# Kernel tuning notes

Hardware: AMD Instinct MI355X
Metric: run time of the kernel (lower is better)

Reference implementation:

```python
"""Hybrid bidirectional encoder trunk: DEPTH post-norm DeepNorm layers.

Token-mixing sub-layer: one combined input projection whose output columns are
partitioned into three parallel head groups that all read the same input:
  * Hyena order-2 gated long convolution (512 channels, 8 groups x 64): centred
    width-3 short conv on (v, x1, x2), bidirectional implicit filters of length
    SEQ from a Sin-FFN over sinusoidal position features times an exponential
    decay window, applied by FFT with zero padding to 2L;
  * differential attention (4 heads, q/k halves of dim 64, values of dim 128,
    rotary theta=10000 on the full q/k head dim, learned lambda, per-head RMS
    sub-norm, swept over 128-query blocks);
  * memory cross-attention (4 heads of dim 128) into 256 memory tokens.
Group outputs are concatenated (1536) and mapped by one output projection:
  x <- LayerNorm(alpha * x + mix(x)).
Channel sub-layer: gated MLP with a centred width-3 depthwise conv between the
up-projection and the SiLU gate:  x <- LayerNorm(alpha * x + ffn(x)).

Inputs: x (BATCH, SEQ, D_MODEL), mem (BATCH, 256, D_MODEL), per-layer weights
stacked on a leading DEPTH axis.  Output: (BATCH, SEQ, D_MODEL).
"""
import math
import jax
import jax.numpy as jnp
from jax import lax

D_MODEL = 1024
BATCH = 16
SEQ = 2048
DEPTH = 1

MEM_TOKENS = 256
HYENA_WIDTH = 512
HYENA_ORDER = 2
FILTER_EMB = 33
FILTER_HIDDEN = 64
FILTER_OUT_SCALE = 0.1
HYENA_TARGET = 1e-2
HYENA_FAST_DECAY_PCT = 0.3
HYENA_SLOW_DECAY_PCT = 1.5
HYENA_MIN_DECAY = math.log(HYENA_TARGET) / HYENA_FAST_DECAY_PCT
HYENA_MAX_DECAY = math.log(HYENA_TARGET) / HYENA_SLOW_DECAY_PCT
DIFF_HEADS = 4
DIFF_HEAD_DIM = 64
DIFF_WIDTH = DIFF_HEADS * 2 * DIFF_HEAD_DIM
MEM_HEADS = 4
MEM_HEAD_DIM = 128
MEM_WIDTH = MEM_HEADS * MEM_HEAD_DIM
MIX_WIDTH = HYENA_WIDTH + DIFF_WIDTH + MEM_WIDTH
IN_WIDTH = 3 * HYENA_WIDTH + 3 * DIFF_WIDTH + MEM_WIDTH
D_FF = 2816
SHORT_CONV = 3
ROPE_THETA = 10000.0
Q_BLOCK = 128
LN_EPS = 1e-5
RMS_EPS = 1e-5
DEEPNORM_ALPHA = (2.0 * DEPTH) ** 0.25
DEEPNORM_BETA = (8.0 * DEPTH) ** -0.25


def layer_norm(x, g, b):
    xf = x.astype(jnp.float32)
    mu = jnp.mean(xf, axis=-1, keepdims=True)
    xc = xf - mu
    var = jnp.mean(xc * xc, axis=-1, keepdims=True)
    return (xc * lax.rsqrt(var + LN_EPS) * g.astype(jnp.float32) + b.astype(jnp.float32)).astype(x.dtype)


def dwconv3(x, w, b):
    xp = jnp.pad(x, ((0, 0), (1, 1), (0, 0)))
    return xp[:, :-2] * w[0] + xp[:, 1:-1] * w[1] + xp[:, 2:] * w[2] + b


def rope_tables(seq_len, dim):
    inv_freq = ROPE_THETA ** (-jnp.arange(0, dim, 2, dtype=jnp.float32) / dim)
    ang = jnp.arange(seq_len, dtype=jnp.float32)[:, None] * inv_freq[None, :]
    ang = jnp.concatenate([ang, ang], axis=-1)
    return jnp.cos(ang), jnp.sin(ang)


def apply_rope(t, cos, sin):
    half = t.shape[-1] // 2
    tf = t.astype(jnp.float32)
    rot = jnp.concatenate([-tf[..., half:], tf[..., :half]], axis=-1)
    return (tf * cos + rot * sin).astype(t.dtype)


def hyena_filter_spectrum(seq_len, w1, b1, freq, w2, b2, w3):
    '''rfft of the bidirectional implicit filters laid out on 2L points: (L+1, ORDER, C).'''
    f32 = jnp.float32
    t = jnp.linspace(0.0, 1.0, seq_len, dtype=f32)[:, None]
    bands = (FILTER_EMB - 1) // 2
    fr = jnp.linspace(1e-4, bands - 1, bands, dtype=f32)[None, :]
    w = 2.0 * math.pi * jnp.arange(seq_len, dtype=f32)[:, None] / seq_len
    z = jnp.concatenate([t, jnp.cos(fr * w), -jnp.sin(fr * w)], axis=-1)
    freq = freq.astype(f32)
    h = jnp.sin(freq * (z @ w1.astype(f32) + b1.astype(f32)))
    h = jnp.sin(freq * (h @ w2.astype(f32) + b2.astype(f32)))
    h = h @ w3.astype(f32)
    deltas = jnp.abs(jnp.linspace(HYENA_MIN_DECAY, HYENA_MAX_DECAY, HYENA_WIDTH, dtype=f32))
    decay = jnp.exp(-t * deltas[None, :])
    h = h.reshape(seq_len, HYENA_ORDER, 2, HYENA_WIDTH) * decay[:, None, None, :]
    h_fwd, h_bwd = h[:, :, 0], h[:, :, 1]
    k = jnp.concatenate([h_fwd, jnp.zeros_like(h_fwd[:1]), h_bwd[:0:-1]], axis=0)
    return jnp.fft.rfft(k, axis=0)


def fft_long_conv(z, k_f, bias):
    L = z.shape[1]
    z_f = jnp.fft.rfft(z, n=2 * L, axis=1)
    y = jnp.fft.irfft(z_f * k_f[None], n=2 * L, axis=1)[:, :L]
    return y + z * bias


def hyena_mixer(u, conv_w, conv_b, k_f, bias):
    u = dwconv3(u, conv_w, conv_b).astype(jnp.float32)
    v, x1, x2 = jnp.split(u, 3, axis=-1)
    bias = bias.astype(jnp.float32)
    z = x1 * fft_long_conv(v, k_f[:, 0], bias[0])
    z = x2 * fft_long_conv(z, k_f[:, 1], bias[1])
    return z


def diff_attention(q, k, v, lam_params, subln_g, lambda_init):
    B, S = q.shape[0], q.shape[1]
    d = DIFF_HEAD_DIM
    cos, sin = rope_tables(S, d)
    q = apply_rope(jnp.transpose(q, (0, 2, 3, 1, 4)), cos, sin)
    k = apply_rope(jnp.transpose(k, (0, 2, 3, 1, 4)), cos, sin)
    v = jnp.transpose(v, (0, 2, 1, 3))
    lp = lam_params.astype(jnp.float32)
    lam = jnp.exp(jnp.sum(lp[0] * lp[1])) - jnp.exp(jnp.sum(lp[2] * lp[3])) + lambda_init
    scale = d ** -0.5
    n_blk = S // Q_BLOCK
    q_blocks = jnp.moveaxis(q.reshape(B, DIFF_HEADS, 2, n_blk, Q_BLOCK, d), 3, 0)

    def attend(q_blk):
        s = jnp.einsum('bhcqd,bhckd->bhcqk', q_blk, k).astype(jnp.float32) * scale
        p = jax.nn.softmax(s, axis=-1)
        a = p[:, :, 0] - lam * p[:, :, 1]
        return jnp.einsum('bhqk,bhke->bhqe', a.astype(v.dtype), v)

    o = lax.map(attend, q_blocks)
    o = jnp.moveaxis(o, 0, 2).reshape(B, DIFF_HEADS, S, 2 * d)
    of = o.astype(jnp.float32)
    of = of * lax.rsqrt(jnp.mean(of * of, axis=-1, keepdims=True) + RMS_EPS)
    of = of * subln_g.astype(jnp.float32) * (1.0 - lambda_init)
    return jnp.transpose(of, (0, 2, 1, 3)).reshape(B, S, DIFF_WIDTH).astype(v.dtype)


def memory_attention(q, mem, w_kv):
    B, S = q.shape[0], q.shape[1]
    M = mem.shape[1]
    q = q.reshape(B, S, MEM_HEADS, MEM_HEAD_DIM)
    kv = mem @ w_kv
    k, v = jnp.split(kv, 2, axis=-1)
    k = k.reshape(B, M, MEM_HEADS, MEM_HEAD_DIM)
    v = v.reshape(B, M, MEM_HEADS, MEM_HEAD_DIM)
    s = jnp.einsum('bshd,bmhd->bhsm', q, k).astype(jnp.float32) * (MEM_HEAD_DIM ** -0.5)
    p = jax.nn.softmax(s, axis=-1)
    o = jnp.einsum('bhsm,bmhd->bshd', p.astype(v.dtype), v)
    return o.reshape(B, S, MEM_WIDTH)


def setup_inputs(seed: int = 0) -> dict:
    key = jax.random.key(seed)
    ks = jax.random.split(key, 24)
    f32 = jnp.float32

    def nrm(k, shape, scale):
        return jax.random.normal(k, shape, f32) * scale

    L = DEPTH
    return {
        'x': nrm(ks[0], (BATCH, SEQ, D_MODEL), 1.0),
        'mem': nrm(ks[1], (BATCH, MEM_TOKENS, D_MODEL), 1.0),
        'w_in': nrm(ks[2], (L, D_MODEL, IN_WIDTH), D_MODEL ** -0.5),
        'hy_conv_w': nrm(ks[3], (L, SHORT_CONV, 3 * HYENA_WIDTH), SHORT_CONV ** -0.5),
        'hy_conv_b': nrm(ks[4], (L, 3 * HYENA_WIDTH), 0.02),
        'hy_w1': nrm(ks[5], (L, FILTER_EMB, FILTER_HIDDEN), FILTER_EMB ** -0.5),
        'hy_b1': nrm(ks[6], (L, FILTER_HIDDEN), 0.1),
        'hy_freq': 1.0 + nrm(ks[7], (L, FILTER_HIDDEN), 0.1),
        'hy_w2': nrm(ks[8], (L, FILTER_HIDDEN, FILTER_HIDDEN), FILTER_HIDDEN ** -0.5),
        'hy_b2': nrm(ks[9], (L, FILTER_HIDDEN), 0.1),
        'hy_w3': nrm(ks[10], (L, FILTER_HIDDEN, 2 * HYENA_ORDER * HYENA_WIDTH), FILTER_OUT_SCALE * FILTER_HIDDEN ** -0.5),
        'hy_bias': nrm(ks[11], (L, HYENA_ORDER, HYENA_WIDTH), 0.5),
        'diff_lambda': nrm(ks[12], (L, 4, DIFF_HEAD_DIM), 0.1),
        'diff_subln_g': 1.0 + nrm(ks[13], (L, 2 * DIFF_HEAD_DIM), 0.02),
        'mem_w_kv': nrm(ks[14], (L, D_MODEL, 2 * MEM_WIDTH), D_MODEL ** -0.5),
        'w_out': nrm(ks[15], (L, MIX_WIDTH, D_MODEL), DEEPNORM_BETA * MIX_WIDTH ** -0.5),
        'ln1_g': 1.0 + nrm(ks[16], (L, D_MODEL), 0.02),
        'ln1_b': nrm(ks[17], (L, D_MODEL), 0.02),
        'ffn_w_up': nrm(ks[18], (L, D_MODEL, 2 * D_FF), D_MODEL ** -0.5),
        'ffn_conv_w': nrm(ks[19], (L, SHORT_CONV, 2 * D_FF), SHORT_CONV ** -0.5),
        'ffn_conv_b': nrm(ks[20], (L, 2 * D_FF), 0.02),
        'ffn_w_down': nrm(ks[21], (L, D_FF, D_MODEL), DEEPNORM_BETA * D_FF ** -0.5),
        'ln2_g': 1.0 + nrm(ks[22], (L, D_MODEL), 0.02),
        'ln2_b': nrm(ks[23], (L, D_MODEL), 0.02),
    }


def reference(x, mem, w_in, hy_conv_w, hy_conv_b, hy_w1, hy_b1, hy_freq, hy_w2, hy_b2, hy_w3,
              hy_bias, diff_lambda, diff_subln_g, mem_w_kv, w_out, ln1_g, ln1_b,
              ffn_w_up, ffn_conv_w, ffn_conv_b, ffn_w_down, ln2_g, ln2_b):
    B, S = x.shape[0], x.shape[1]
    s1 = 3 * HYENA_WIDTH
    s2 = s1 + DIFF_WIDTH
    s3 = s2 + DIFF_WIDTH
    s4 = s3 + DIFF_WIDTH
    for l in range(DEPTH):
        lambda_init = 0.8 - 0.6 * math.exp(-0.3 * l)
        proj = x @ w_in[l]
        hy_u, dq, dk, dv, mq = jnp.split(proj, [s1, s2, s3, s4], axis=-1)
        k_f = hyena_filter_spectrum(S, hy_w1[l], hy_b1[l], hy_freq[l], hy_w2[l], hy_b2[l], hy_w3[l])
        y_h = hyena_mixer(hy_u, hy_conv_w[l], hy_conv_b[l], k_f, hy_bias[l]).astype(x.dtype)
        y_d = diff_attention(dq.reshape(B, S, DIFF_HEADS, 2, DIFF_HEAD_DIM),
                             dk.reshape(B, S, DIFF_HEADS, 2, DIFF_HEAD_DIM),
                             dv.reshape(B, S, DIFF_HEADS, 2 * DIFF_HEAD_DIM),
                             diff_lambda[l], diff_subln_g[l], lambda_init)
        y_m = memory_attention(mq, mem, mem_w_kv[l])
        mix = jnp.concatenate([y_h, y_d, y_m], axis=-1) @ w_out[l]
        x = layer_norm(DEEPNORM_ALPHA * x + mix, ln1_g[l], ln1_b[l])
        h = dwconv3(x @ ffn_w_up[l], ffn_conv_w[l], ffn_conv_b[l])
        g, u = jnp.split(h, 2, axis=-1)
        y = (jax.nn.silu(g) * u) @ ffn_w_down[l]
        x = layer_norm(DEEPNORM_ALPHA * x + y, ln2_g[l], ln2_b[l])
    return x
```

## Files before the change

### kernel.hip

```cpp
#include <hip/hip_runtime.h>
#include <hip/hip_cooperative_groups.h>
#include <cstdio>
#include <cstdint>
namespace cg = cooperative_groups;
#define LAS __attribute__((address_space(3)))
namespace pg8 {
#define PG8_LAS __attribute__((address_space(3)))
typedef unsigned short bf16_t;
typedef short bf16x8 __attribute__((ext_vector_type(8)));
typedef float f32x4 __attribute__((ext_vector_type(4)));
typedef unsigned u32x4 __attribute__((ext_vector_type(4)));
constexpr int BM = 256, BK = 64, HALF = 128, HTB = HALF * BK * 2  , STAGE_BYTES = 8 * HTB, NXCD = 8, WGM = 8;

__host__ __device__ __forceinline__ int lds_byte(int r, int c) { const int st = (r >> 4) * 2 + (c >> 5), rr = r & 15, cc = c & 31, ob = rr * 64 + cc * 2; return st * 1024 + (ob ^ (((ob >> 9) & 1) << 5)); }
__host__ __device__ __forceinline__ void stage_rc(int b, int& R, int& C) { const int st = b / 1024, sb = b % 1024, swz = sb ^ (((sb >> 9) & 1) << 5); R = (st >> 1) * 16 + swz / 64; C = (st & 1) * 32 + (swz % 64) / 2; }
__host__ __device__ __forceinline__ int perm32(int rho) { const int n = rho >> 4, i = rho & 15; return 8 * (i >> 2) + 4 * n + (i & 3); }

struct Unit { int pm, pn; };
struct Gemm { const bf16_t* A; const bf16_t* Bt; int M, N, K; };

struct StaticOrder {
    int nM, nN, nwg, G, c;
    __host__ __device__ void init(int M, int N, int G_, int c_) { nM = M / BM; nN = N / BM; nwg = nM * nN; G = G_; c = c_; }
    __host__ __device__ bool next(int i, Unit& u) const {
// ... 112 lines not shown
                    for (int n = 0; n < 2; ++n) acc[a][b][m][n] = (f32x4){0.f, 0.f, 0.f, 0.f};
        cur = nxt; cA = nA; cB = nB; ++ui;
        if constexpr (ALIGN_EPI) { if (wr == 1) PG8_BAR; }
    }
    PG8_WAIT_V(0);
    if constexpr (!ALIGN_EPI) { if (wr == 0) PG8_BAR; }
    PG8_BAR;
    if constexpr (Epi::AFTER_DRAIN) { E.fused(acc, cur, wr, wc, fr, fq, lds, wid, lane); S.done(cur); }
#undef PG8_SA
#undef PG8_SB
#undef PG8_STAGE
#undef PG8_LDA
#undef PG8_LDB
#undef PG8_MMA
#undef PG8_WAIT_V
#undef PG8_WAIT_L
#undef PG8_BAR
#undef PG8_SCHED
}
}

using pg8::bf16_t; using pg8::bf16x8; using pg8::f32x4; using pg8::u32x4;
typedef float f32x16 __attribute__((ext_vector_type(16)));
typedef unsigned u32x2 __attribute__((ext_vector_type(2)));
typedef short bf16x4 __attribute__((ext_vector_type(4)));

constexpr int NB = 16, SEQ = 2048, DM = 1024, NT = NB * SEQ, MEMT = 256, NMT = NB * MEMT, HW = 512, INW = 3584, DFF = 2816, MIXW = 1536;
constexpr float ALPHA = 1.189207115002721f;
constexpr float LN_EPS = 1e-5f, RMS_EPS = 1e-5f;
constexpr int NTHR = 512, NWAVE = 8;
constexpr int LDS_BYTES = 151552;

constexpr size_t MiB = 1048576;
constexpr size_t WS_WALL = 0;
constexpr size_t WS_WKV  = 7 * MiB;
constexpr size_t WS_WOUT = 9 * MiB;
constexpr size_t WS_WUP  = 12 * MiB;
constexpr size_t WS_WDN  = 23 * MiB;
constexpr size_t WS_ROPE = 29 * MiB;
constexpr size_t WS_STAT = 29 * MiB + 524288;
constexpr size_t WS_XB   = 30 * MiB;
constexpr size_t WS_X1B  = 30 * MiB;
constexpr size_t WS_HTD  = 94 * MiB;
constexpr size_t WS_MEMB = 110 * MiB;
constexpr size_t WS_QKM  = 118 * MiB;
constexpr size_t WS_HT   = 214 * MiB;
constexpr size_t WS_KMEM = 342 * MiB;
constexpr size_t WS_VMT  = 346 * MiB;
constexpr size_t WS_KF   = 350 * MiB;
constexpr size_t WS_MIX  = 382 * MiB;
constexpr size_t WS_HH   = 96 * MiB;
constexpr size_t WS_ACT  = 272 * MiB;
constexpr size_t WS_BAR  = 478 * MiB;
constexpr size_t WS_END  = 478 * MiB + 65536;

__device__ __forceinline__ unsigned pk2(float lo, float hi) { unsigned r; asm volatile("v_cvt_pk_bf16_f32 %0, %1, %2" : "=v"(r) : "v"(lo), "v"(hi)); return r; }
__device__ __forceinline__ float bf2f(bf16_t v) { return __uint_as_float((unsigned)v << 16); }
__device__ __forceinline__ float lo2f(unsigned v) { return __uint_as_float(v << 16); }
__device__ __forceinline__ float hi2f(unsigned v) { return __uint_as_float(v & 0xffff0000u); }
#define LDS_WAIT() asm volatile("s_waitcnt lgkmcnt(0)" ::: "memory")

#ifndef FFT_HOST
#define FFT_FN __device__ __forceinline__
#define FFT_SYNC() __syncthreads()
typedef float cplx __attribute__((ext_vector_type(2)));
typedef LAS cplx* fftbuf_t;
FFT_FN float cos2pi(float r) { return __builtin_amdgcn_cosf(r); }
FFT_FN float sin2pi(float r) { return __builtin_amdgcn_sinf(r); }
#endif
FFT_FN cplx mk2(float x, float y) { cplx r; r.x = x; r.y = y; return r; }
FFT_FN cplx cadd(cplx a, cplx b) { return mk2(a.x + b.x, a.y + b.y); }
FFT_FN cplx csub(cplx a, cplx b) { return mk2(a.x - b.x, a.y - b.y); }
FFT_FN cplx cmul(cplx a, cplx b) { return mk2(a.x * b.x - a.y * b.y, a.x * b.y + a.y * b.x); }
template <bool INV> FFT_FN cplx muli(cplx a) { return INV ? mk2(-a.y, a.x) : mk2(a.y, -a.x); }
FFT_FN int padi(int i) { return i + (i >> 3); }

template <bool INV> FFT_FN void dft8(cplx (&v)[8]) {
    const float R = 0.70710678118654752f;
    const cplx a0 = cadd(v[0], v[4]), a1 = csub(v[0], v[4]), a2 = cadd(v[2], v[6]), a3 = muli<INV>(csub(v[2], v[6]));
    const cplx a4 = cadd(v[1], v[5]), a5 = csub(v[1], v[5]), a6 = cadd(v[3], v[7]), a7 = muli<INV>(csub(v[3], v[7]));
    const cplx b0 = cadd(a0, a2), b2 = csub(a0, a2), b1 = cadd(a1, a3), b3 = csub(a1, a3);
    const cplx b4 = cadd(a4, a6), b6 = muli<INV>(csub(a4, a6));
    const cplx t5 = cadd(a5, a7), t7 = csub(a5, a7);
    cplx b5, b7;
    if (!INV) { b5 = mk2((t5.x + t5.y) * R, (t5.y - t5.x) * R); b7 = mk2((t7.y - t7.x) * R, -(t7.x + t7.y) * R); }
    else      { b5 = mk2((t5.x - t5.y) * R, (t5.x + t5.y) * R); b7 = mk2(-(t7.x + t7.y) * R, (t7.x - t7.y) * R); }
    v[0] = cadd(b0, b4); v[4] = csub(b0, b4); v[1] = cadd(b1, b5); v[5] = csub(b1, b5);
    v[2] = cadd(b2, b6); v[6] = csub(b2, b6); v[3] = cadd(b3, b7); v[7] = csub(b3, b7);
}
template <int S, bool INV> FFT_FN void twid(cplx (&v)[8], int tid) {
    if (S > 1) {
        const int j = tid % S; const float rev = (float)j * (1.0f / (8.0f * S));
        const float c = cos2pi(rev), s = sin2pi(rev);
        const cplx w1 = mk2(c, INV ? s : -s);
        const cplx w2 = cmul(w1, w1), w3 = cmul(w2, w1), w4 = cmul(w2, w2), w5 = cmul(w4, w1), w6 = cmul(w4, w2), w7 = cmul(w4, w3);
        v[1] = cmul(v[1], w1); v[2] = cmul(v[2], w2); v[3] = cmul(v[3], w3); v[4] = cmul(v[4], w4);
        v[5] = cmul(v[5], w5); v[6] = cmul(v[6], w6); v[7] = cmul(v[7], w7);
    }
}
template <int S> FFT_FN void ld8(fftbuf_t X, int tid, cplx (&v)[8]) {
    const int base = (tid / S) * 8 * S + (tid % S);
#pragma unroll
    for (int k = 0; k < 8; ++k) v[k] = X[padi(base + S * k)];
}
template <int S> FFT_FN void st8(fftbuf_t X, int tid, const cplx (&v)[8]) {
    const int base = (tid / S) * 8 * S + (tid % S);
#pragma unroll
// ... 37 lines not shown
    ld8<8>(X, tid, v); twid<8, true>(v, tid); dft8<true>(v); st8<8>(X, tid, v); FFT_SYNC();
    ld8<64>(X, tid, v); twid<64, true>(v, tid); dft8<true>(v); st8<64>(X, tid, v); FFT_SYNC();
    ld8<512>(X, tid, v); twid<512, true>(v, tid); dft8<true>(v);
}
#endif

struct OneUnit { int pm, pn; bool on;
    __device__ __forceinline__ bool next(int i, pg8::Unit& u) const { if (!on || i > 0) return false; u.pm = pm; u.pn = pn; return true; }
    __device__ __forceinline__ void a_ready(const pg8::Unit&) const {}
    __device__ __forceinline__ void done(const pg8::Unit&) const {}
    __device__ __forceinline__ long a_off(const pg8::Unit& u, size_t tstep) const { return (long)((size_t)u.pm * tstep); }
    __device__ __forceinline__ int lda(int K) const { return K; }
    __device__ __forceinline__ size_t kstep_a() const { return 128; } };

struct EpiB {
    static constexpr bool PERM = true, AFTER_DRAIN = false;
    bf16_t* O; int ldc;
    __device__ __forceinline__ void operator()(const f32x4 (&acc)[2][2][4][2], const pg8::Unit& u, int wr, int wc, int fr, int fq) const {
        const int row0 = u.pm * 256 + wr * 64 + fr, col0 = u.pn * 256 + wc * 32 + 8 * fq;
#pragma unroll
        for (int ai = 0; ai < 2; ++ai)
#pragma unroll
            for (int m = 0; m < 4; ++m) { bf16_t* rowp = O + (size_t)(row0 + ai * 128 + m * 16) * ldc + col0;
#pragma unroll
                for (int bj = 0; bj < 2; ++bj) { const f32x4 v0 = acc[ai][bj][m][0], v1 = acc[ai][bj][m][1];
                    u32x4 w; w.x = pk2(v0[0], v0[1]); w.y = pk2(v0[2], v0[3]); w.z = pk2(v1[0], v1[1]); w.w = pk2(v1[2], v1[3]);
                    *(u32x4*)(rowp + bj * 128) = w; } }
    }
};
struct EpiRope {
    static constexpr bool PERM = true, AFTER_DRAIN = false;
    bf16_t* O; const float2* rope;
    __device__ __forceinline__ void operator()(const f32x4 (&acc)[2][2][4][2], const pg8::Unit& u, int wr, int wc, int fr, int fq) const {
        const int row0 = u.pm * 256 + wr * 64 + fr, col0 = u.pn * 256 + wc * 32 + 8 * fq;
        const bool rot = u.pn < 4;
#pragma unroll
        for (int ai = 0; ai < 2; ++ai)
#pragma unroll
            for (int m = 0; m < 4; ++m) { const int row = row0 + ai * 128 + m * 16; bf16_t* rowp = O + (size_t)row * MIXW + col0;
#pragma unroll
                for (int bj = 0; bj < 2; ++bj) { f32x4 v0 = acc[ai][bj][m][0], v1 = acc[ai][bj][m][1];
                    if (rot) { const int pos = row & (SEQ - 1), i0 = ((col0 + bj * 128) & 63) >> 1;
                        const f32x4* rp = (const f32x4*)(rope + pos * 32 + i0); const f32x4 r0 = rp[0], r1 = rp[1];
                        f32x4 o0, o1;
                        o0[0] = v0[0] * r0[0] - v0[1] * r0[1]; o0[1] = v0[1] * r0[0] + v0[0] * r0[1];
                        o0[2] = v0[2] * r0[2] - v0[3] * r0[3]; o0[3] = v0[3] * r0[2] + v0[2] * r0[3];
                        o1[0] = v1[0] * r1[0] - v1[1] * r1[1]; o1[1] = v1[1] * r1[0] + v1[0] * r1[1];
                        o1[2] = v1[2] * r1[2] - v1[3] * r1[3]; o1[3] = v1[3] * r1[2] + v1[2] * r1[3];
                        v0 = o0; v1 = o1; }
                    u32x4 w; w.x = pk2(v0[0], v0[1]); w.y = pk2(v0[2], v0[3]); w.z = pk2(v1[0], v1[1]); w.w = pk2(v1[2], v1[3]);
                    *(u32x4*)(rowp + bj * 128) = w; } }
    }
};
struct EpiRes {
    static constexpr bool PERM = false, AFTER_DRAIN = false;
    const float* X; float* O;
    __device__ __forceinline__ void operator()(const f32x4 (&acc)[2][2][4][2], const pg8::Unit& u, int wr, int wc, int fr, int fq) const {
        const int row0 = u.pm * 256 + wr * 64 + fr, col0 = u.pn * 256 + wc * 32 + 4 * fq;
#pragma unroll
        for (int ai = 0; ai < 2; ++ai) {
            f32x4 xv[4][2][2];
#pragma unroll
            for (int m = 0; m < 4; ++m)
#pragma unroll
                for (int bj = 0; bj < 2; ++bj)
#pragma unroll
                    for (int n = 0; n < 2; ++n) xv[m][bj][n] = *(const f32x4*)(X + (size_t)(row0 + ai * 128 + m * 16) * DM + col0 + bj * 128 + 16 * n);
            asm volatile("" ::: "memory");
#pragma unroll
            for (int m = 0; m < 4; ++m)
#pragma unroll
                for (int bj = 0; bj < 2; ++bj)
#pragma unroll
                    for (int n = 0; n < 2; ++n) *(f32x4*)(O + (size_t)(row0 + ai * 128 + m * 16) * DM + col0 + bj * 128 + 16 * n) = acc[ai][bj][m][n] + xv[m][bj][n] * ALPHA;
        }
    }
};
struct EpiRes2 {
    static constexpr bool PERM = false, AFTER_DRAIN = false;
    const float* R; float* O; const float2* stat; const float* g; const float* b;
    __device__ __forceinline__ void operator()(const f32x4 (&acc)[2][2][4][2], const pg8::Unit& u, int wr, int wc, int fr, int fq) const {
        const int row0 = u.pm * 256 + wr * 64 + fr, col0 = u.pn * 256 + wc * 32 + 4 * fq;
#pragma unroll
        for (int ai = 0; ai < 2; ++ai)
#pragma unroll
            for (int bj = 0; bj < 2; ++bj) {
                f32x4 rv[4][2], gv[2], bv[2]; float2 st[4];
#pragma unroll
                for (int m = 0; m < 4; ++m) { const int row = row0 + ai * 128 + m * 16; st[m] = stat[row];
#pragma unroll
                    for (int n = 0; n < 2; ++n) rv[m][n] = *(const f32x4*)(R + (size_t)row * DM + col0 + bj * 128 + 16 * n); }
#pragma unroll
                for (int n = 0; n < 2; ++n) { gv[n] = *(const f32x4*)(g + col0 + bj * 128 + 16 * n); bv[n] = *(const f32x4*)(b + col0 + bj * 128 + 16 * n); }
                asm volatile("" ::: "memory");
#pragma unroll
                for (int m = 0; m < 4; ++m)
#pragma unroll
                    for (int n = 0; n < 2; ++n) { const f32x4 x1 = (rv[m][n] - st[m].x) * st[m].y * gv[n] + bv[n];
                        *(f32x4*)(O + (size_t)(row0 + ai * 128 + m * 16) * DM + col0 + bj * 128 + 16 * n) = acc[ai][bj][m][n] + x1 * ALPHA; }
            }
    }
};

struct KbOrder : pg8::StaticOrder {
    __device__ __forceinline__ int lda(int) const { return 64; }
    __device__ __forceinline__ size_t kstep_a() const { return (size_t)NT * 64 * 2; }
};
struct RevOrder : pg8::StaticOrder {
    __device__ __forceinline__ bool next(int i, pg8::Unit& u) const { const int rounds = (nwg + G - 1) / G; if (i >= rounds) return false; return pg8::StaticOrder::next(rounds - 1 - i, u); }
};
constexpr int CWL_OFF = 131072 + 1024 + 8192;
struct FfnOrder : pg8::StaticOrder {
    const float* cw; const float* cb; LAS unsigned char* lds; mutable int cnt;
    __device__ __forceinline__ long a_off(const pg8::Unit& u, size_t) const { return ((long)u.pm * 254 - 1) * (long)(DM * 2); }
    __device__ __forceinline__ void a_ready(const pg8::Unit& u) const {
        const int tid = threadIdx.x, w = __builtin_amdgcn_readfirstlane(tid >> 6), lane = tid & 63, buf = cnt & 1; ++cnt;
        const float* src = (w < 3) ? cw + (size_t)w * (2 * DFF) : (w < 6) ? cw + (size_t)(w - 3) * (2 * DFF) + DFF : (w == 6) ? cb : cb + DFF;
        src += u.pn * 128 + lane * 4;
        if (lane < 32) __builtin_amdgcn_global_load_lds((const unsigned*)src, (LAS unsigned*)(lds + CWL_OFF + buf * 4096 + w * 512), 16, 0, 0);
    }
};
constexpr int FFN_MT = 130;
constexpr int XCH_OFF = 131072 + 1024;
__device__ __forceinline__ float dpp_ror1(float v)  { return __int_as_float(__builtin_amdgcn_update_dpp(0, __float_as_int(v), 0x121, 0xF, 0xF, false)); }
__device__ __forceinline__ float dpp_ror15(float v) { return __int_as_float(__builtin_amdgcn_update_dpp(0, __float_as_int(v), 0x12F, 0xF, 0xF, false)); }
struct EpiFfn {
    static constexpr bool PERM = true, AFTER_DRAIN = false;
    bf16_t* ACT; LAS unsigned char* lds; mutable int ecnt;
    __device__ __forceinline__ void operator()(const f32x4 (&acc)[2][2][4][2], const pg8::Unit& u, int wr, int wc, int fr, int fq) const {
        LAS float* XC = (LAS float*)(lds + XCH_OFF);
        const LAS float* WL = (const LAS float*)(lds + CWL_OFF + (ecnt & 1) * 4096); ++ecnt;
        const int colw = wc * 32 + 8 * fq;
        if (fr == 0 || fr == 15) {
            const int edge = (fr == 15) ? 1 : 0, m = (fr == 15) ? 3 : 0;
#pragma unroll
            for (int ai = 0; ai < 2; ++ai)
#pragma unroll
                for (int bj = 0; bj < 2; ++bj)
#pragma unroll
                    for (int n = 0; n < 2; ++n) { const f32x4 v = (m == 0) ? acc[ai][bj][0][n] : acc[ai][bj][3][n];
                        *(LAS f32x4*)(XC + ((ai * 2 + wr) * 2 + edge) * 256 + bj * 128 + colw + 4 * n) = v; }
        }
        asm volatile("s_waitcnt lgkmcnt(0)" ::: "memory"); __builtin_amdgcn_s_barrier(); asm volatile("" ::: "memory");
        const int slot0 = wr * 64 + fr, row_base = u.pm * 254 - 1;
#pragma unroll
        for (int bj = 0; bj < 2; ++bj) {
            const int gc = (u.pn * 256 + bj * 128 + colw) >> 1;
            const LAS float* wl = WL + ((bj * 128 + colw) >> 1);
            f32x4 wg[3], wu[3];
#pragma unroll
            for (int j = 0; j < 3; ++j) { wg[j] = *(const LAS f32x4*)(wl + j * 128); wu[j] = *(const LAS f32x4*)(wl + (3 + j) * 128); }
            const f32x4 bg = *(const LAS f32x4*)(wl + 6 * 128), bu = *(const LAS f32x4*)(wl + 7 * 128);
#pragma unroll
            for (int ai = 0; ai < 2; ++ai) {
                const int gidx = ai * 2 + wr;
                f32x4 pe[2], ne[2];
#pragma unroll
                for (int n = 0; n < 2; ++n) {
                    pe[n] = (gidx > 0) ? *(const LAS f32x4*)(XC + (((gidx - 1) * 2) + 1) * 256 + bj * 128 + colw + 4 * n) : (f32x4){0.f, 0.f, 0.f, 0.f};
                    ne[n] = (gidx < 3) ? *(const LAS f32x4*)(XC + (((gidx + 1) * 2) + 0) * 256 + bj * 128 + colw + 4 * n) : (f32x4){0.f, 0.f, 0.f, 0.f}; }
#pragma unroll
                for (int m = 0; m < 4; ++m) {
                    const int slot = ai * 128 + slot0 + m * 16, row = row_base + slot, t = row & (SEQ - 1);
                    f32x4 hv[2];
#pragma unroll
                    for (int n = 0; n < 2; ++n) {
                        const f32x4 cur = acc[ai][bj][m][n], prv = acc[ai][bj][m == 0 ? 0 : m - 1][n], nxt = acc[ai][bj][m == 3 ? 3 : m + 1][n];
                        f32x4 up, dn;
#pragma unroll
                        for (int e = 0; e < 4; ++e) { up[e] = dpp_ror1(fr == 15 ? prv[e] : cur[e]); dn[e] = dpp_ror15(fr == 0 ? nxt[e] : cur[e]); }
                        if (m == 0 && fr == 0) up = pe[n];
                        if (m == 3 && fr == 15) dn = ne[n];
                        if (t == 0) up = (f32x4){0.f, 0.f, 0.f, 0.f};
                        if (t == SEQ - 1) dn = (f32x4){0.f, 0.f, 0.f, 0.f};
                        const f32x4 w0 = n ? wu[0] : wg[0], w1 = n ? wu[1] : wg[1], w2 = n ? wu[2] : wg[2], bb = n ? bu : bg;
                        hv[n] = w0 * up + w1 * cur + w2 * dn + bb; }
// ... 372 lines not shown
struct XcdBarrier {
    unsigned* bar; unsigned x;
    volatile LAS unsigned* st;
};

__device__ __forceinline__ XcdBarrier xcd_barrier_post(unsigned* bar, volatile LAS unsigned* st) {
    XcdBarrier b; b.bar = bar; b.x = xb_xcc_id(); b.st = st;
    if (threadIdx.x == 0) (void)xb_add(&bar[XB_XCNT(b.x)], 1u);
    return b;
}
__device__ __forceinline__ void xcd_barrier_complete(unsigned* bar, unsigned x, unsigned& nloc, unsigned& nx) {
    const unsigned G = gridDim.x * gridDim.y * gridDim.z;
    unsigned sum, cnt, mine, sp = 0u;
    for (;;) {
        sum = 0u; cnt = 0u; mine = 0u;
#pragma unroll
        for (unsigned j = 0; j < 16; ++j) { const unsigned c = xb_ld(&bar[XB_XCNT(j)]); sum += c; cnt += (c > 0u) ? 1u : 0u; mine = (j == x) ? c : mine; }
        if (sum == G) break;
        __builtin_amdgcn_s_sleep(1);
        if ((++sp & 255u) == 0u) { if (xb_ld(&bar[XB_TMO])) break; if (sp > XB_SPIN_CAP) { atomicAdd(&bar[XB_TMO], 1u); break; } }
    }
    nloc = mine > 0u ? mine : 1u; nx = cnt > 0u ? cnt : 1u;
}

__device__ __forceinline__ void xcd_barrier(const XcdBarrier& b) {
    asm volatile("s_waitcnt vmcnt(0)" ::: "memory");
    __syncthreads();
    if (threadIdx.x == 0) {
        unsigned* bar = b.bar;
        __builtin_amdgcn_s_waitcnt(0);
        unsigned nloc = b.st[0], nx = b.st[1];
        if (nloc == 0u) { xcd_barrier_complete(bar, b.x, nloc, nx); b.st[0] = nloc; b.st[1] = nx; }
        const unsigned old = xb_add(&bar[XB_XSUB(b.x)], 1u);
        const unsigned gen = old / nloc;
        if (old + 1u == (gen + 1u) * nloc) {
            __builtin_amdgcn_fence(__ATOMIC_RELEASE, "agent");
            asm volatile("s_waitcnt vmcnt(0)" ::: "memory");
            const unsigned og = xb_add(&bar[XB_TOP], 1u);
            const unsigned tg = og / nx;
            if (og + 1u == (tg + 1u) * nx) xb_add(&bar[XB_TOPGEN], 1u);
            else XB_SPIN(xb_ld(&bar[XB_TOPGEN]) == tg, bar);
            __builtin_amdgcn_fence(__ATOMIC_ACQUIRE, "agent");
            xb_add(&bar[XB_XGEN(b.x)], 1u);
            asm volatile("s_waitcnt vmcnt(0)" ::: "memory");
        } else {
            XB_SPIN(xb_ld(&bar[XB_XGEN(b.x)]) == gen, bar);
            __builtin_amdgcn_fence(__ATOMIC_ACQUIRE, "agent");
            asm volatile("s_waitcnt vmcnt(0)" ::: "memory");
        }
    }
    __syncthreads();
}

#ifndef PH_MASK
#define PH_MASK 0xFFFFFF
#endif
#define PH(k) ((PH_MASK >> (k)) & 1)
#ifndef G5ORDER
#define G5ORDER KbOrder
#endif
#ifndef REP_P0
#define REP_P0 1
#endif
#ifndef REP_G1
#define REP_G1 1
#endif
#ifndef REP_DIFF
#define REP_DIFF 1
#endif
#ifndef REP_HY
#define REP_HY 1
#endif
#ifndef REP_MEM
#define REP_MEM 1
#endif
#ifndef REP_G3
#define REP_G3 1
#endif
#ifndef REP_G4
#define REP_G4 1
#endif
#ifndef REP_LN1
#define REP_LN1 1
#endif
struct Args { const float* in[24]; float* out; unsigned char* ws; };
__global__ void __launch_bounds__(NTHR, 2) hybrid_fwd(Args a) {
    extern __shared__ __attribute__((aligned(16))) unsigned char smem[];
    LAS unsigned char* lds = (LAS unsigned char*)smem;
    cg::grid_group grid = cg::this_grid();
    volatile LAS unsigned* bst = (volatile LAS unsigned*)(lds + 131072 + 64);
    if (threadIdx.x < 2) bst[threadIdx.x] = 0u;
    __syncthreads();
    const XcdBarrier bar = xcd_barrier_post((unsigned*)(a.ws + WS_BAR), bst);
    const int G = gridDim.x;
#define NEWPHASE() int tid_ = threadIdx.x, cu_ = blockIdx.x; asm volatile("" : "+v"(tid_)); asm volatile("" : "+s"(cu_)); const int tid = tid_, cu = cu_; (void)tid; (void)cu;
    unsigned char* ws = a.ws;
    bf16_t* WALL = (bf16_t*)(ws + WS_WALL); bf16_t* XB = (bf16_t*)(ws + WS_XB); bf16_t* MEMB = (bf16_t*)(ws + WS_MEMB); bf16_t* WKV = (bf16_t*)(ws + WS_WKV);
    bf16_t* QKM = (bf16_t*)(ws + WS_QKM); bf16_t* HT = (bf16_t*)(ws + WS_HT); bf16_t* KMEM = (bf16_t*)(ws + WS_KMEM); bf16_t* VMT = (bf16_t*)(ws + WS_VMT);
    float2* KF = (float2*)(ws + WS_KF); bf16_t* MIX = (bf16_t*)(ws + WS_MIX); float2* STAT = (float2*)(ws + WS_STAT);
    bf16_t* X1B = (bf16_t*)(ws + WS_X1B); bf16_t* HH = (bf16_t*)(ws + WS_HH); bf16_t* ACT = (bf16_t*)(ws + WS_ACT);

    for (int rep = 0; rep < REP_P0; ++rep) { NEWPHASE(); if (PH(0)) p0_prep(a.in, ws, lds, tid); }
    if (a.ws == nullptr) grid.sync();
    xcd_barrier(bar);

    for (int rep = 0; rep < REP_G1; ++rep) {
    if (PH(1)) { NEWPHASE(); pg8::Gemm g{XB, WALL, NT, 1536, DM}; pg8::StaticOrder S; S.init(g.M, g.N, G, cu);
      EpiRope E{QKM, (const float2*)(ws + WS_ROPE)};
      pg8::gemm_phase<EpiRope, pg8::StaticOrder, true, true>(lds, g, S, E); }
    if (PH(2)) { NEWPHASE(); pg8::Gemm g{WALL + (size_t)1536 * DM, XB, 2048, NT, DM}; pg8::StaticOrder S; S.init(g.M, g.N, G, cu);
      EpiB E{HT, NT};
      pg8::gemm_phase<EpiB, pg8::StaticOrder, true, true>(lds, g, S, E); }
    }
    if (PH(3)) { NEWPHASE(); const bool isK = cu < 32, on = cu < 64; const int c2 = cu - 32;
      pg8::Gemm g; EpiB E; OneUnit S;
      if (isK) { g = pg8::Gemm{MEMB, WKV, NMT, 512, DM}; E = EpiB{KMEM, 512}; S = OneUnit{cu >> 1, cu & 1, on}; }
      else { g = pg8::Gemm{WKV + (size_t)512 * DM, MEMB, 512, NMT, DM}; E = EpiB{VMT, NMT}; S = OneUnit{(c2 >> 4) & 1, c2 & 15, on}; }
      pg8::gemm_phase<EpiB, OneUnit, false, true>(lds, g, S, E);
      __syncthreads();
      if (!on) for (int it = cu - 64; it < 1024; it += G - 64) filter_fft_item((const float*)(ws + WS_HTD), KF, lds, it, tid); }
    xcd_barrier(bar);

    { NEWPHASE(); const int xcd = cu & 7, j = cu >> 3;
      float lam;
      { const float* lp = a.in[12]; const int l6 = tid & 63; float s01 = lp[l6] * lp[64 + l6], s23 = lp[128 + l6] * lp[192 + l6];
#pragma unroll
        for (int o = 1; o < 64; o <<= 1) { s01 += __shfl_xor(s01, o); s23 += __shfl_xor(s23, o); }
        lam = expf(s01) - expf(s23) + 0.2f; }
      if (PH(4)) for (int i = 0; i < 4 * REP_DIFF; ++i) {
          const int bh = ((i & 3) * 8 + xcd) * 2 + (j >> 4), qblk = j & 15, b = bh >> 2, hd = bh & 3;
          const size_t tok0 = (size_t)b * SEQ;
          attn_unit<2>(lds, QKM + (tok0 + qblk * 128) * MIXW + hd * 128, MIXW, QKM + tok0 * MIXW + 512 + hd * 128, MIXW,
                       HT + (size_t)(1536 + hd * 128) * NT + tok0, NT, SEQ, 0.125f * 1.4426950408889634f,
                       MIX + (tok0 + qblk * 128) * MIXW + 512 + hd * 128, MIXW, lam, a.in[13], tid); }
      if (PH(5)) for (int i = 0; i < 2 * REP_MEM; ++i) {
          const int bh = ((i & 1) * 8 + xcd) * 4 + (j >> 3), qblk = j & 7, b = bh >> 2, hd = bh & 3;
          const size_t tok0 = (size_t)b * SEQ;
          attn_unit<1>(lds, QKM + (tok0 + qblk * 256) * MIXW + 1024 + hd * 128, MIXW, KMEM + (size_t)b * MEMT * 512 + hd * 128, 512,
                       VMT + (size_t)(hd * 128) * NMT + b * MEMT, NMT, MEMT, 0.08838834764831845f * 1.4426950408889634f,
                       MIX + (tok0 + qblk * 256) * MIXW + 1024 + hd * 128, MIXW, 0.f, nullptr, tid); }
      if (PH(6)) for (int i = 0; i < 2 * REP_HY; ++i) {
          const int cgp = ((i & 1) * 8 + xcd) * 4 + (j >> 3), bp = j & 7;
          hyena_item(HT, KF, a.in[3], a.in[4], a.in[11], MIX, lds, bp, cgp, tid); } }
    xcd_barrier(bar);

#ifdef REP_SYNC
    for (int rep = 0; rep < REP_SYNC; ++rep) xcd_barrier(bar);
#endif
    for (int rep = 0; rep < REP_G3; ++rep) if (PH(7)) { NEWPHASE(); pg8::Gemm g{MIX, (const bf16_t*)(ws + WS_WOUT), NT, DM, MIXW}; pg8::StaticOrder S; S.init(g.M, g.N, G, cu);
      EpiRes E{a.in[0], a.out};
      pg8::gemm_phase<EpiRes, pg8::StaticOrder, true, true>(lds, g, S, E); }
    xcd_barrier(bar);
    for (int rep = 0; rep < REP_LN1; ++rep) if (PH(8)) { NEWPHASE(); ln_rows<true>(a.out, X1B, STAT, a.in[16], a.in[17], tid); }
    xcd_barrier(bar);
    for (int rep = 0; rep < REP_G4; ++rep) if (PH(9)) { NEWPHASE(); pg8::Gemm g{X1B, (const bf16_t*)(ws + WS_WUP), FFN_MT * 256, 2 * DFF, DM}; FfnOrder S; S.init(g.M, g.N, G, cu); S.cw = a.in[19]; S.cb = a.in[20]; S.lds = lds; S.cnt = 0;
      EpiFfn E{ACT, lds, 0};
      pg8::gemm_phase<EpiFfn, FfnOrder, true, true>(lds, g, S, E); }
    xcd_barrier(bar);
    if (PH(11)) { NEWPHASE(); pg8::Gemm g{ACT, (const bf16_t*)(ws + WS_WDN), NT, DM, DFF}; G5ORDER S; S.init(g.M, g.N, G, cu);
      EpiRes2 E{a.out, a.out, STAT, a.in[16], a.in[17]};
#ifdef REP_G5
      { EpiRes2 E2{a.out, (float*)(ws + WS_HH), STAT, a.in[16], a.in[17]}; pg8::gemm_phase<EpiRes2, G5ORDER, true, true>(lds, g, S, E2); xcd_barrier(bar); }
#endif
      pg8::gemm_phase<EpiRes2, G5ORDER, true, true>(lds, g, S, E); }
    xcd_barrier(bar);
#ifdef REP_LN2
    { NEWPHASE(); ln_rows<false>(a.out, nullptr, nullptr, a.in[22], a.in[23], tid, (float*)(ws + WS_HH)); xcd_barrier(bar); }
#endif
    if (PH(12)) { NEWPHASE(); ln_rows<false>(a.out, nullptr, nullptr, a.in[22], a.in[23], tid); }
}

extern "C" void kernel_launch(void* const* d_in, const int* in_sizes, int n_in, void* d_out, int out_size, void* d_ws, size_t ws_size, hipStream_t stream) {
    static int grid = 0;
    if (grid == 0) {
        if (n_in != 24 || out_size != NT * DM || ws_size < WS_END) { fprintf(stderr, "kernel_launch: unexpected shapes (n_in %d, out %d, ws %zu)\n", n_in, out_size, ws_size); grid = -1; return; }
        int dev = 0, cus = 0, per_cu = 0;
        hipGetDevice(&dev); hipDeviceGetAttribute(&cus, hipDeviceAttributeMultiprocessorCount, dev);
        if (hipFuncSetAttribute((const void*)hybrid_fwd, hipFuncAttributeMaxDynamicSharedMemorySize, LDS_BYTES) != hipSuccess) { fprintf(stderr, "kernel_launch: hipFuncSetAttribute failed\n"); grid = -1; return; }
        if (hipOccupancyMaxActiveBlocksPerMultiprocessor(&per_cu, (const void*)hybrid_fwd, NTHR, LDS_BYTES) != hipSuccess || per_cu < 1) { fprintf(stderr, "kernel_launch: occupancy query says %d\n", per_cu); per_cu = 1; }
        (void)hipGetLastError();
        grid = cus * per_cu;
        fprintf(stderr, "kernel_launch: grid %d (cus %d x %d)\n", grid, cus, per_cu);
    }
    if (grid < 0) return;
    if (hipMemsetAsync((char*)d_ws + WS_BAR, 0, XCD_BAR_WORDS * 4, stream) != hipSuccess) { fprintf(stderr, "kernel_launch: memset failed\n"); return; }
    Args a{};
    for (int i = 0; i < 24; ++i) a.in[i] = (const float*)d_in[i];
    a.out = (float*)d_out; a.ws = (unsigned char*)d_ws;
    void* args[] = {&a};
    const hipError_t e = hipLaunchCooperativeKernel((const void*)hybrid_fwd, dim3(grid), dim3(NTHR), args, LDS_BYTES, stream);
    if (e != hipSuccess) fprintf(stderr, "kernel_launch: cooperative launch failed: %s (grid %d)\n", hipGetErrorString(e), grid);
}
```

Baseline: 1.683 ms.

## Fuse LayerNorms into residual GEMM epilogues via paired-panel partial-stat exchange

The out-projection and down-projection GEMM epilogues now accumulate per-row sum and sum-of-squares partials in LDS. With a 256-workgroup grid, each workgroup is pinned to a fixed pair of 256-row tiles and one column quarter. The four workgroups sharing a row panel exchange their partials through global memory and a small counter-based rendezvous, then each applies the LayerNorm to its own columns. This removes the separate LayerNorm passes and two grid-wide barriers, at the cost of a static tile assignment, a spin-wait between workgroup groups, and a one-pass variance formula that is less numerically robust.

```diff
diff --git a/kernel.hip b/kernel.hip
--- a/kernel.hip
+++ b/kernel.hip
@@ -188,7 +188,9 @@
 constexpr size_t WS_HH   = 96 * MiB;
 constexpr size_t WS_ACT  = 272 * MiB;
 constexpr size_t WS_BAR  = 478 * MiB;
-constexpr size_t WS_END  = 478 * MiB + 65536;
+constexpr size_t WS_CNT  = 478 * MiB + 16384;
+constexpr size_t WS_XG   = 478 * MiB + 65536;
+constexpr size_t WS_END  = 478 * MiB + 65536 + 2 * MiB;
 
 __device__ __forceinline__ unsigned pk2(float lo, float hi) { unsigned r; asm volatile("v_cvt_pk_bf16_f32 %0, %1, %2" : "=v"(r) : "v"(lo), "v"(hi)); return r; }
 __device__ __forceinline__ float bf2f(bf16_t v) { return __uint_as_float((unsigned)v << 16); }
@@ -332,11 +334,17 @@
                     *(u32x4*)(rowp + bj * 128) = w; } }
     }
 };
+constexpr int XCH_OFF = 131072 + 1024;
+__device__ __forceinline__ void stat_put(LAS cplx* ST, int rowl, int wc, int fq, float s1, float s2, bool first) {
+    s1 += __shfl_xor(s1, 16); s2 += __shfl_xor(s2, 16); s1 += __shfl_xor(s1, 32); s2 += __shfl_xor(s2, 32);
+    if (fq == 0) { LAS cplx* p = ST + rowl * 4 + wc; cplx v; v.x = s1; v.y = s2; if (!first) { const cplx o = *p; v.x += o.x; v.y += o.y; } *p = v; }
+}
 struct EpiRes {
     static constexpr bool PERM = false, AFTER_DRAIN = false;
-    const float* X; float* O;
+    const float* X; float* O; LAS unsigned char* lds; mutable int ecnt;
     __device__ __forceinline__ void operator()(const f32x4 (&acc)[2][2][4][2], const pg8::Unit& u, int wr, int wc, int fr, int fq) const {
         const int row0 = u.pm * 256 + wr * 64 + fr, col0 = u.pn * 256 + wc * 32 + 4 * fq;
+        LAS cplx* ST = (LAS cplx*)(lds + XCH_OFF) + (ecnt & 1) * 1024; const bool first = true; ++ecnt;
 #pragma unroll
         for (int ai = 0; ai < 2; ++ai) {
             f32x4 xv[4][2][2];
@@ -348,19 +356,23 @@
                     for (int n = 0; n < 2; ++n) xv[m][bj][n] = *(const f32x4*)(X + (size_t)(row0 + ai * 128 + m * 16) * DM + col0 + bj * 128 + 16 * n);
             asm volatile("" ::: "memory");
 #pragma unroll
-            for (int m = 0; m < 4; ++m)
+            for (int m = 0; m < 4; ++m) { float s1 = 0.f, s2 = 0.f;
 #pragma unroll
                 for (int bj = 0; bj < 2; ++bj)
 #pragma unroll
-                    for (int n = 0; n < 2; ++n) *(f32x4*)(O + (size_t)(row0 + ai * 128 + m * 16) * DM + col0 + bj * 128 + 16 * n) = acc[ai][bj][m][n] + xv[m][bj][n] * ALPHA;
+                    for (int n = 0; n < 2; ++n) { const f32x4 o = acc[ai][bj][m][n] + xv[m][bj][n] * ALPHA;
+                        *(f32x4*)(O + (size_t)(row0 + ai * 128 + m * 16) * DM + col0 + bj * 128 + 16 * n) = o;
+                        s1 += (o[0] + o[1]) + (o[2] + o[3]); s2 += (o[0] * o[0] + o[1] * o[1]) + (o[2] * o[2] + o[3] * o[3]); }
+                stat_put(ST, ai * 128 + wr * 64 + m * 16 + fr, wc, fq, s1, s2, first); }
         }
     }
 };
 struct EpiRes2 {
     static constexpr bool PERM = false, AFTER_DRAIN = false;
-    const float* R; float* O; const float2* stat; const float* g; const float* b;
+    const float* R; float* O; const float2* stat; const float* g; const float* b; LAS unsigned char* lds; mutable int ecnt;
     __device__ __forceinline__ void operator()(const f32x4 (&acc)[2][2][4][2], const pg8::Unit& u, int wr, int wc, int fr, int fq) const {
         const int row0 = u.pm * 256 + wr * 64 + fr, col0 = u.pn * 256 + wc * 32 + 4 * fq;
+        LAS cplx* ST = (LAS cplx*)(lds + XCH_OFF) + (ecnt & 1) * 1024; const bool first = true; ++ecnt;
 #pragma unroll
         for (int ai = 0; ai < 2; ++ai)
 #pragma unroll
@@ -374,15 +386,28 @@
                 for (int n = 0; n < 2; ++n) { gv[n] = *(const f32x4*)(g + col0 + bj * 128 + 16 * n); bv[n] = *(const f32x4*)(b + col0 + bj * 128 + 16 * n); }
                 asm volatile("" ::: "memory");
 #pragma unroll
-                for (int m = 0; m < 4; ++m)
-#pragma unroll
-                    for (int n = 0; n < 2; ++n) { const f32x4 x1 = (rv[m][n] - st[m].x) * st[m].y * gv[n] + bv[n];
-                        *(f32x4*)(O + (size_t)(row0 + ai * 128 + m * 16) * DM + col0 + bj * 128 + 16 * n) = acc[ai][bj][m][n] + x1 * ALPHA; }
+                for (int m = 0; m < 4; ++m) { float s1 = 0.f, s2 = 0.f;
+#pragma unroll
+                    for (int n = 0; n < 2; ++n) { const f32x4 x1 = (rv[m][n] - st[m].x) * st[m].y * gv[n] + bv[n]; const f32x4 o = acc[ai][bj][m][n] + x1 * ALPHA;
+                        *(f32x4*)(O + (size_t)(row0 + ai * 128 + m * 16) * DM + col0 + bj * 128 + 16 * n) = o;
+                        s1 += (o[0] + o[1]) + (o[2] + o[3]); s2 += (o[0] * o[0] + o[1] * o[1]) + (o[2] * o[2] + o[3] * o[3]); }
+                    stat_put(ST, ai * 128 + wr * 64 + m * 16 + fr, wc, fq, s1, s2, first && bj == 0); }
             }
     }
 };
-
+struct PairOrder : pg8::StaticOrder {
+    bool pair;
+    __device__ __forceinline__ static int vcu_of(int c) { return (c & 7) * 32 + (c >> 3); }
+    __device__ __forceinline__ bool next(int i, pg8::Unit& u) const {
+        if (!pair) return pg8::StaticOrder::next(i, u);
+        if (i > 1) return false;
+        const int v = vcu_of(c); u.pm = 2 * (v >> 2) + i; u.pn = v & 3; return true; }
+};
 struct KbOrder : pg8::StaticOrder {
+    __device__ __forceinline__ int lda(int) const { return 64; }
+    __device__ __forceinline__ size_t kstep_a() const { return (size_t)NT * 64 * 2; }
+};
+struct PairKb : PairOrder {
     __device__ __forceinline__ int lda(int) const { return 64; }
     __device__ __forceinline__ size_t kstep_a() const { return (size_t)NT * 64 * 2; }
 };
@@ -401,7 +426,6 @@
     }
 };
 constexpr int FFN_MT = 130;
-constexpr int XCH_OFF = 131072 + 1024;
 __device__ __forceinline__ float dpp_ror1(float v)  { return __int_as_float(__builtin_amdgcn_update_dpp(0, __float_as_int(v), 0x121, 0xF, 0xF, false)); }
 __device__ __forceinline__ float dpp_ror15(float v) { return __int_as_float(__builtin_amdgcn_update_dpp(0, __float_as_int(v), 0x12F, 0xF, 0xF, false)); }
 struct EpiFfn {
@@ -880,6 +904,52 @@
     __syncthreads();
 }
 
+template <int MODE> __device__ __forceinline__ void panel_finish(LAS unsigned char* lds, float* io, bf16_t* x1b, float2* stat, const float* g, const float* b, unsigned long long* XG, unsigned* CNT, int cu, int tid) {
+    const int v = PairOrder::vcu_of(cu), q = v >> 2, j = v & 3, lane = tid & 63, wave = tid >> 6;
+    LAS cplx* ST = (LAS cplx*)(lds + XCH_OFF); LAS cplx* MR = (LAS cplx*)lds;
+    asm volatile("s_waitcnt lgkmcnt(0)" ::: "memory"); __syncthreads();
+    const int ui = tid >> 8, rowl = tid & 255;
+    float m1, m2;
+    { const cplx a0 = ST[tid * 4 + 0], a1 = ST[tid * 4 + 1], a2 = ST[tid * 4 + 2], a3 = ST[tid * 4 + 3];
+      m1 = (a0.x + a1.x) + (a2.x + a3.x); m2 = (a0.y + a1.y) + (a2.y + a3.y);
+      __hip_atomic_store(XG + (size_t)((2 * q + ui) * 4 + j) * 256 + rowl, ((unsigned long long)__float_as_uint(m2) << 32) | __float_as_uint(m1), __ATOMIC_RELAXED, __HIP_MEMORY_SCOPE_AGENT); }
+    asm volatile("s_waitcnt vmcnt(0)" ::: "memory");
+    __syncthreads();
+    if (tid == 0) {
+        (void)__hip_atomic_fetch_add(CNT + (2 * q) * 16, 1u, __ATOMIC_RELAXED, __HIP_MEMORY_SCOPE_AGENT);
+        (void)__hip_atomic_fetch_add(CNT + (2 * q + 1) * 16, 1u, __ATOMIC_RELAXED, __HIP_MEMORY_SCOPE_AGENT);
+        unsigned sp = 0;
+        while (__hip_atomic_load(CNT + (2 * q) * 16, __ATOMIC_RELAXED, __HIP_MEMORY_SCOPE_AGENT) < 4u || __hip_atomic_load(CNT + (2 * q + 1) * 16, __ATOMIC_RELAXED, __HIP_MEMORY_SCOPE_AGENT) < 4u) {
+            __builtin_amdgcn_s_sleep(1); if (++sp > (1u << 22)) break; }
+        __builtin_amdgcn_fence(__ATOMIC_ACQUIRE, "agent");
+        asm volatile("s_waitcnt vmcnt(0)" ::: "memory");
+    }
+    __syncthreads();
+    { float t1 = m1, t2 = m2;
+#pragma unroll
+      for (int jj = 1; jj < 4; ++jj) { const unsigned long long w = __hip_atomic_load(XG + (size_t)((2 * q + ui) * 4 + ((j + jj) & 3)) * 256 + rowl, __ATOMIC_RELAXED, __HIP_MEMORY_SCOPE_AGENT);
+          t1 += __uint_as_float((unsigned)w); t2 += __uint_as_float((unsigned)(w >> 32)); }
+      const float mean = t1 * (1.0f / DM), var = fmaxf(t2 * (1.0f / DM) - mean * mean, 0.f), rstd = rsqrtf(var + LN_EPS);
+      cplx mr; mr.x = mean; mr.y = rstd; MR[tid] = mr;
+      if (MODE == 1 && j == 0) { float2 sv; sv.x = mean; sv.y = rstd; stat[(2 * q + ui) * 256 + rowl] = sv; } }
+    __syncthreads();
+    const int cbase = j * 256 + lane * 4;
+    const f32x4 g0 = *(const f32x4*)(g + cbase), b0 = *(const f32x4*)(b + cbase);
+#pragma unroll 1
+    for (int it = 0; it < 8; ++it) {
+        const int u2 = it >> 2, rb = (it & 3) * 8; const size_t rbase = (size_t)((2 * q + u2) * 256 + wave * 32 + rb);
+        f32x4 x0[8];
+#pragma unroll
+        for (int i = 0; i < 8; ++i) x0[i] = *(const f32x4*)(io + (rbase + i) * DM + cbase);
+        asm volatile("" ::: "memory");
+#pragma unroll
+        for (int i = 0; i < 8; ++i) { const cplx mr = MR[u2 * 256 + wave * 32 + rb + i];
+            const f32x4 y0 = (x0[i] - mr.x) * mr.y * g0 + b0;
+            if (MODE == 1) { u32x2 w0; w0.x = pk2(y0[0], y0[1]); w0.y = pk2(y0[2], y0[3]); *(u32x2*)(x1b + (rbase + i) * DM + cbase) = w0; }
+            else *(f32x4*)(io + (rbase + i) * DM + cbase) = y0; }
+    }
+}
+
 #ifndef PH_MASK
 #define PH_MASK 0xFFFFFF
 #endif
@@ -975,27 +1045,22 @@
 #ifdef REP_SYNC
     for (int rep = 0; rep < REP_SYNC; ++rep) xcd_barrier(bar);
 #endif
-    for (int rep = 0; rep < REP_G3; ++rep) if (PH(7)) { NEWPHASE(); pg8::Gemm g{MIX, (const bf16_t*)(ws + WS_WOUT), NT, DM, MIXW}; pg8::StaticOrder S; S.init(g.M, g.N, G, cu);
-      EpiRes E{a.in[0], a.out};
-      pg8::gemm_phase<EpiRes, pg8::StaticOrder, true, true>(lds, g, S, E); }
+    const bool pair = (G == 256);
+    if (PH(7)) { NEWPHASE(); pg8::Gemm g{MIX, (const bf16_t*)(ws + WS_WOUT), NT, DM, MIXW}; PairOrder S; S.init(g.M, g.N, G, cu); S.pair = pair;
+      EpiRes E{a.in[0], a.out, lds, 0};
+      pg8::gemm_phase<EpiRes, PairOrder, true, true>(lds, g, S, E);
+      if (pair) panel_finish<1>(lds, a.out, X1B, STAT, a.in[16], a.in[17], (unsigned long long*)(ws + WS_XG), (unsigned*)(ws + WS_CNT), cu, tid); }
     xcd_barrier(bar);
-    for (int rep = 0; rep < REP_LN1; ++rep) if (PH(8)) { NEWPHASE(); ln_rows<true>(a.out, X1B, STAT, a.in[16], a.in[17], tid); }
-    xcd_barrier(bar);
+    if (!pair) { { NEWPHASE(); ln_rows<true>(a.out, X1B, STAT, a.in[16], a.in[17], tid); } xcd_barrier(bar); }
     for (int rep = 0; rep < REP_G4; ++rep) if (PH(9)) { NEWPHASE(); pg8::Gemm g{X1B, (const bf16_t*)(ws + WS_WUP), FFN_MT * 256, 2 * DFF, DM}; FfnOrder S; S.init(g.M, g.N, G, cu); S.cw = a.in[19]; S.cb = a.in[20]; S.lds = lds; S.cnt = 0;
       EpiFfn E{ACT, lds, 0};
       pg8::gemm_phase<EpiFfn, FfnOrder, true, true>(lds, g, S, E); }
     xcd_barrier(bar);
-    if (PH(11)) { NEWPHASE(); pg8::Gemm g{ACT, (const bf16_t*)(ws + WS_WDN), NT, DM, DFF}; G5ORDER S; S.init(g.M, g.N, G, cu);
-      EpiRes2 E{a.out, a.out, STAT, a.in[16], a.in[17]};
-#ifdef REP_G5
-      { EpiRes2 E2{a.out, (float*)(ws + WS_HH), STAT, a.in[16], a.in[17]}; pg8::gemm_phase<EpiRes2, G5ORDER, true, true>(lds, g, S, E2); xcd_barrier(bar); }
-#endif
-      pg8::gemm_phase<EpiRes2, G5ORDER, true, true>(lds, g, S, E); }
-    xcd_barrier(bar);
-#ifdef REP_LN2
-    { NEWPHASE(); ln_rows<false>(a.out, nullptr, nullptr, a.in[22], a.in[23], tid, (float*)(ws + WS_HH)); xcd_barrier(bar); }
-#endif
-    if (PH(12)) { NEWPHASE(); ln_rows<false>(a.out, nullptr, nullptr, a.in[22], a.in[23], tid); }
+    if (PH(11)) { NEWPHASE(); pg8::Gemm g{ACT, (const bf16_t*)(ws + WS_WDN), NT, DM, DFF}; PairKb S; S.init(g.M, g.N, G, cu); S.pair = pair;
+      EpiRes2 E{a.out, a.out, STAT, a.in[16], a.in[17], lds, 0};
+      pg8::gemm_phase<EpiRes2, PairKb, true, true>(lds, g, S, E);
+      if (pair) panel_finish<2>(lds, a.out, nullptr, nullptr, a.in[22], a.in[23], (unsigned long long*)(ws + WS_XG) + 128 * 4 * 256, (unsigned*)(ws + WS_CNT) + 128 * 16, cu, tid); }
+    if (!pair) { xcd_barrier(bar); { NEWPHASE(); ln_rows<false>(a.out, nullptr, nullptr, a.in[22], a.in[23], tid); } }
 }
 
 extern "C" void kernel_launch(void* const* d_in, const int* in_sizes, int n_in, void* d_out, int out_size, void* d_ws, size_t ws_size, hipStream_t stream) {
@@ -1011,7 +1076,7 @@
         fprintf(stderr, "kernel_launch: grid %d (cus %d x %d)\n", grid, cus, per_cu);
     }
     if (grid < 0) return;
-    if (hipMemsetAsync((char*)d_ws + WS_BAR, 0, XCD_BAR_WORDS * 4, stream) != hipSuccess) { fprintf(stderr, "kernel_launch: memset failed\n"); return; }
+    if (hipMemsetAsync((char*)d_ws + WS_BAR, 0, 32768, stream) != hipSuccess) { fprintf(stderr, "kernel_launch: memset failed\n"); return; }
     Args a{};
     for (int i = 0; i < 24; ++i) a.in[i] = (const float*)d_in[i];
     a.out = (float*)d_out; a.ws = (unsigned char*)d_ws;
```

Measured after the change: 1.673 ms. Within noise of the previous version (-0.6%).
